# Optimization experiments

Hardware: AMD Instinct MI355X
Metric: run time of the kernel (lower is better)

## Reference

```python
import jax, jax.numpy as jnp
from jax import lax
import numpy as np

D_MODEL = 1024
BATCH = 2
SEQ = 8192
DEPTH = 1
DEC_BATCH = 128
DEC_SEQ = 8
PAST_LEN = 2048
PAGE_SIZE = 128

H_FOX = 8
DH_FOX = 64
FOX_BLOCK = 128
FOX_BIAS_CENTER = 2.0
H_GLA = 4
DK_GLA = 64
DV_GLA = 128
GLA_GATE_RANK = 16
GLA_TAU = 16.0
GLA_CHUNK = 64
N_MEM = 256
H_MEM = 4
DH_MEM = D_MODEL // H_MEM
N_KEYS = 128
N_EXPERTS = N_KEYS * N_KEYS
H_PEER = 8
D_KEY = 256
PEER_TOPK = 16
PEER_BLOCK = 256

EPS = 1e-6
NEG_INF = -1e30
FOX_W = H_FOX * DH_FOX
GLA_KW = H_GLA * DK_GLA
GLA_VW = H_GLA * DV_GLA
MIX_W = FOX_W + GLA_VW
IN_SIZES = (FOX_W, FOX_W, FOX_W, H_FOX, GLA_KW, GLA_KW, GLA_VW, GLA_GATE_RANK, GLA_VW)
D_IN = sum(IN_SIZES)


def rmsnorm(x, g):
    xf = x.astype(jnp.float32)
    y = xf * lax.rsqrt(jnp.mean(xf * xf, axis=-1, keepdims=True) + EPS)
    return (y * g.astype(jnp.float32)).astype(x.dtype)


def mixer_inputs(h, w_in, b_fox_f, w_gla_gate2, b_gla_gate):
    B, L, _ = h.shape
    splits = [int(s) for s in np.cumsum(IN_SIZES)[:-1]]
    fq, fk, fv, ff, gq, gk, gv, gg, gr = jnp.split(h @ w_in, splits, axis=-1)
    fq = fq.reshape(B, L, H_FOX, DH_FOX)
    fk = fk.reshape(B, L, H_FOX, DH_FOX)
    fv = fv.reshape(B, L, H_FOX, DH_FOX)
    logf = jax.nn.log_sigmoid((ff + b_fox_f).astype(jnp.float32))
    gq = gq.reshape(B, L, H_GLA, DK_GLA) * (DK_GLA ** -0.5)
    gk = gk.reshape(B, L, H_GLA, DK_GLA)
    gv = gv.reshape(B, L, H_GLA, DV_GLA)
    z = (gg @ w_gla_gate2 + b_gla_gate).astype(jnp.float32)
    log_a = (jax.nn.log_sigmoid(z) / GLA_TAU).reshape(B, L, H_GLA, DK_GLA)
    return fq, fk, fv, logf, gq, gk, gv, log_a, gr


def fox_prompt(q, k, v, logf):
    B, L, H, Dh = q.shape
    scale = Dh ** -0.5
    c_t = jnp.cumsum(logf, axis=1).transpose(0, 2, 1)
    nb = L // FOX_BLOCK
    qb = q.reshape(B, nb, FOX_BLOCK, H, Dh).transpose(1, 0, 2, 3, 4)
    cb = c_t.reshape(B, H, nb, FOX_BLOCK).transpose(2, 0, 1, 3)
    starts = jnp.arange(nb, dtype=jnp.int32) * FOX_BLOCK
    k_pos = jnp.arange(L, dtype=jnp.int32)

    def block(args):
        qi, ci, s0 = args
        s = jnp.einsum('bqhd,bkhd->bhqk', qi, k).astype(jnp.float32) * scale
        s = s + ci[..., :, None] - c_t[:, :, None, :]
        q_pos = s0 + jnp.arange(FOX_BLOCK, dtype=jnp.int32)
        s = jnp.where(k_pos[None, :] <= q_pos[:, None], s, NEG_INF)
        p = jax.nn.softmax(s, axis=-1).astype(v.dtype)
        return jnp.einsum('bhqk,bkhd->bqhd', p, v)

    o = lax.map(block, (qb, cb, starts))
    return o.transpose(1, 0, 2, 3, 4).reshape(B, L, H * Dh)


def fox_sample(q, k, v, logf, k_past, v_past, logf_past):
    B, L, H, Dh = q.shape
    P = k_past.shape[1]
    scale = Dh ** -0.5
    c_past = jnp.cumsum(logf_past.astype(jnp.float32), axis=1).transpose(0, 2, 1)
    c_new = c_past[:, :, -1:] + jnp.cumsum(logf, axis=1).transpose(0, 2, 1)
    s_past = jnp.einsum('bqhd,bkhd->bhqk', q, k_past).astype(jnp.float32) * scale
    s_past = s_past + c_new[..., :, None] - c_past[:, :, None, :]
    s_new = jnp.einsum('bqhd,bkhd->bhqk', q, k).astype(jnp.float32) * scale
    s_new = s_new + c_new[..., :, None] - c_new[:, :, None, :]
    s_new = jnp.where(jnp.tril(jnp.ones((L, L), dtype=bool)), s_new, NEG_INF)
    p = jax.nn.softmax(jnp.concatenate([s_past, s_new], axis=-1), axis=-1).astype(v.dtype)
    o = jnp.einsum('bhqk,bkhd->bqhd', p[..., :P], v_past) + jnp.einsum('bhqk,bkhd->bqhd', p[..., P:], v)
    return o.reshape(B, L, H * Dh)


def gla_chunk_size(L):
    return GLA_CHUNK if L % GLA_CHUNK == 0 else L


def gla_chunked(q, k, v, log_a, s0, chunk):
    B, L, H, dk = q.shape
    dv = v.shape[-1]
    n = L // chunk

    def blk(t):
        return t.astype(jnp.float32).reshape(B, n, chunk, H, t.shape[-1]).transpose(0, 3, 1, 2, 4)

    q, k, v, la = blk(q), blk(k), blk(v), blk(log_a)
    b = jnp.cumsum(la, axis=3)
    b_last = b[:, :, :, -1:, :]
    q_dec = q * jnp.exp(b)
    att = jnp.einsum('bhncd,bhnsd->bhncs', q_dec, k * jnp.exp(-b))
    att = jnp.where(jnp.tril(jnp.ones((chunk, chunk), dtype=bool)), att, 0.0)
    o_intra = jnp.einsum('bhncs,bhnse->bhnce', att, v)
    chunk_kv = jnp.einsum('bhnsd,bhnse->nbhde', k * jnp.exp(b_last - b), v)
    decay = jnp.exp(b_last[:, :, :, 0, :]).transpose(2, 0, 1, 3)

    def step(S, inp):
        dec, kv = inp
        return dec[..., None] * S + kv, S

    s_final, s_prev = lax.scan(step, s0.astype(jnp.float32), (decay, chunk_kv))
    o_inter = jnp.einsum('bhncd,nbhde->bhnce', q_dec, s_prev)
    o = (o_intra + o_inter).transpose(0, 2, 3, 1, 4).reshape(B, L, H, dv)
    return o, s_final


def mix_out(fox_o, gla_o, gr, g_gla_out, w_out):
    B, L = fox_o.shape[:2]
    gla_n = rmsnorm(gla_o, g_gla_out.reshape(H_GLA, DV_GLA)).reshape(B, L, GLA_VW)
    gla_n = gla_n * jax.nn.silu(gr.astype(jnp.float32))
    merged = jnp.concatenate([fox_o, gla_n.astype(fox_o.dtype)], axis=-1)
    return merged @ w_out


def memory_kv(mem, g_mem, w_mem_k, w_mem_v):
    B, M, _ = mem.shape
    m = rmsnorm(mem, g_mem)
    return (m @ w_mem_k).reshape(B, M, H_MEM, DH_MEM), (m @ w_mem_v).reshape(B, M, H_MEM, DH_MEM)


def cross_attn(h, mk, mv, w_q, w_o):
    B, L, _ = h.shape
    q = (h @ w_q).reshape(B, L, H_MEM, DH_MEM)
    s = jnp.einsum('blhd,bmhd->bhlm', q, mk).astype(jnp.float32) * (DH_MEM ** -0.5)
    p = jax.nn.softmax(s, axis=-1).astype(mv.dtype)
    o = jnp.einsum('bhlm,bmhd->blhd', p, mv).reshape(B, L, H_MEM * DH_MEM)
    return o @ w_o


def peer_ffn(h, w_q, subkeys, u, v):
    shp = h.shape
    hf = h.reshape(-1, shp[-1])
    T = hf.shape[0]
    pad = (-T) % PEER_BLOCK
    hp = jnp.pad(hf, ((0, pad), (0, 0))).reshape(-1, PEER_BLOCK, shp[-1])

    def block(hb):
        q = (hb @ w_q).reshape(PEER_BLOCK, H_PEER, 2, D_KEY // 2)
        s1 = jnp.einsum('thd,kd->thk', q[:, :, 0], subkeys[0]).astype(jnp.float32)
        s2 = jnp.einsum('thd,kd->thk', q[:, :, 1], subkeys[1]).astype(jnp.float32)
        v1, i1 = lax.top_k(s1, PEER_TOPK)
        v2, i2 = lax.top_k(s2, PEER_TOPK)
        cand = (v1[..., :, None] + v2[..., None, :]).reshape(PEER_BLOCK, H_PEER, PEER_TOPK * PEER_TOPK)
        sc, ci = lax.top_k(cand, PEER_TOPK)
        e = (jnp.take_along_axis(i1, ci // PEER_TOPK, axis=-1) * N_KEYS
             + jnp.take_along_axis(i2, ci % PEER_TOPK, axis=-1))
        g = jax.nn.softmax(sc, axis=-1)
        a = jax.nn.gelu(jnp.einsum('thkd,td->thk', u[e], hb).astype(jnp.float32))
        w = (g * a).astype(hb.dtype)
        return jnp.einsum('thk,thkd->td', w, v[e])

    out = lax.map(block, hp).reshape(-1, shp[-1])[:T]
    return out.reshape(shp)


def setup_inputs(seed: int = 0) -> dict:
    key = jax.random.key(seed)
    ks = iter(jax.random.split(key, 32))

    def nrm(shape, scale):
        return jax.random.normal(next(ks), shape, jnp.float32) * scale

    def gain(shape):
        return 1.0 + nrm(shape, 0.02)

    n_pages = PAST_LEN // PAGE_SIZE
    n_pool = (DEC_BATCH * n_pages * 5) // 4
    x_prompt = nrm((BATCH, SEQ, D_MODEL), 1.0)
    x_sample = nrm((DEC_BATCH, DEC_SEQ, D_MODEL), 1.0)
    cache_fox_k = nrm((DEPTH, n_pool, PAGE_SIZE, H_FOX, DH_FOX), 1.0)
    cache_fox_v = nrm((DEPTH, n_pool, PAGE_SIZE, H_FOX, DH_FOX), 1.0)
    cache_fox_logf = jax.nn.log_sigmoid(FOX_BIAS_CENTER + nrm((DEPTH, n_pool, PAGE_SIZE, H_FOX), 1.0))
    state_gla = nrm((DEPTH, DEC_BATCH, H_GLA, DK_GLA, DV_GLA), 1.0)
    cache_mem_k = nrm((DEPTH, DEC_BATCH, N_MEM, H_MEM, DH_MEM), 1.0)
    cache_mem_v = nrm((DEPTH, DEC_BATCH, N_MEM, H_MEM, DH_MEM), 1.0)
    page_table = jax.random.permutation(next(ks), n_pool)[:DEC_BATCH * n_pages]
    page_table = page_table.reshape(DEC_BATCH, n_pages).astype(jnp.int32)
    mem_prompt = nrm((BATCH, N_MEM, D_MODEL), 1.0)
    return {
        'x_prompt': x_prompt,
        'x_sample': x_sample,
        'cache_fox_k': cache_fox_k,
        'cache_fox_v': cache_fox_v,
        'cache_fox_logf': cache_fox_logf,
        'state_gla': state_gla,
        'cache_mem_k': cache_mem_k,
        'cache_mem_v': cache_mem_v,
        'page_table': page_table,
        'mem_prompt': mem_prompt,
        'g_mix': gain((DEPTH, D_MODEL)),
        'w_in': nrm((DEPTH, D_MODEL, D_IN), D_MODEL ** -0.5),
        'b_fox_f': FOX_BIAS_CENTER + nrm((DEPTH, H_FOX), 0.1),
        'w_gla_gate2': nrm((DEPTH, GLA_GATE_RANK, GLA_KW), GLA_GATE_RANK ** -0.5),
        'b_gla_gate': nrm((DEPTH, GLA_KW), 0.1),
        'g_gla_out': gain((DEPTH, GLA_VW)),
        'w_out': nrm((DEPTH, MIX_W, D_MODEL), MIX_W ** -0.5),
        'g_cross': gain((DEPTH, D_MODEL)),
        'g_mem': gain((DEPTH, D_MODEL)),
        'w_mem_k': nrm((DEPTH, D_MODEL, H_MEM * DH_MEM), D_MODEL ** -0.5),
        'w_mem_v': nrm((DEPTH, D_MODEL, H_MEM * DH_MEM), D_MODEL ** -0.5),
        'w_cross_q': nrm((DEPTH, D_MODEL, H_MEM * DH_MEM), D_MODEL ** -0.5),
        'w_cross_o': nrm((DEPTH, H_MEM * DH_MEM, D_MODEL), D_MODEL ** -0.5),
        'g_ffn': gain((DEPTH, D_MODEL)),
        'peer_w_q': nrm((DEPTH, D_MODEL, H_PEER * D_KEY), D_MODEL ** -0.5),
        'peer_subkeys': nrm((DEPTH, 2, N_KEYS, D_KEY // 2), (D_KEY // 2) ** -0.5),
        'peer_u': nrm((DEPTH, N_EXPERTS, D_MODEL), D_MODEL ** -0.5),
        'peer_v': nrm((DEPTH, N_EXPERTS, D_MODEL), D_MODEL ** -0.5),
        'g_final': gain((D_MODEL,)),
    }


def reference(x_prompt, x_sample, cache_fox_k, cache_fox_v, cache_fox_logf, state_gla,
              cache_mem_k, cache_mem_v, page_table, mem_prompt, g_mix, w_in, b_fox_f,
              w_gla_gate2, b_gla_gate, g_gla_out, w_out, g_cross, g_mem, w_mem_k, w_mem_v,
              w_cross_q, w_cross_o, g_ffn, peer_w_q, peer_subkeys, peer_u, peer_v, g_final):
    xp, xs = x_prompt, x_sample
    Bp, Lp = xp.shape[:2]
    Bs, Ls = xs.shape[:2]
    fk_p, fv_p, fl_p, gs_p, mk_p, mv_p = [], [], [], [], [], []
    fk_s, fv_s, fl_s, gs_s = [], [], [], []
# ... rest of the reference not shown
```

## Files before the change

kernel.hip:

```cpp
#define PH_MAX 13
#include <hip/hip_runtime.h>
#include <cstdio>
#include <cstdint>

namespace pg8 {
#define PG8_LAS __attribute__((address_space(3)))
typedef unsigned short bf16_t;
typedef short bf16x8 __attribute__((ext_vector_type(8)));
typedef float f32x4 __attribute__((ext_vector_type(4)));
typedef unsigned u32x4 __attribute__((ext_vector_type(4)));
typedef unsigned u32x2 __attribute__((ext_vector_type(2)));
constexpr int BM = 256, BK = 64, HALF = 128, HTB = HALF * BK * 2  , STAGE_BYTES = 8 * HTB, NXCD = 8, WGM = 8;

__host__ __device__ __forceinline__ int lds_byte(int r, int c) { const int st = (r >> 4) * 2 + (c >> 5), rr = r & 15, cc = c & 31, ob = rr * 64 + cc * 2; return st * 1024 + (ob ^ (((ob >> 9) & 1) << 5)); }
__host__ __device__ __forceinline__ void stage_rc(int b, int& R, int& C) { const int st = b / 1024, sb = b % 1024, swz = sb ^ (((sb >> 9) & 1) << 5); R = (st >> 1) * 16 + swz / 64; C = (st & 1) * 32 + (swz % 64) / 2; }

struct Unit { int pm, pn; };
struct Gemm { const bf16_t* A; const bf16_t* Bt; int lda, ldb, K; };

struct StaticOrder {
    int nM, nN, nwg, G, c;
    __host__ __device__ void init(int M, int N, int G_, int c_) { nM = M / BM; nN = N / BM; nwg = nM * nN; G = G_; c = c_; }
    __host__ __device__ bool next(int i, Unit& u) const {
        const long L = (long)i * G + c; if (L >= nwg) return false;
// ... 681 lines not shown
        const float y0 = o[0] * r * ggo[0] * silu(gr[0]), y1 = o[1] * r * ggo[1] * silu(gr[1]);
        *(unsigned*)((bf16*)(ws + WS_MERGED) + (size_t)(row0 + t) * DM + 512 + h * 128 + 2 * F.lane) = pk2(y0, y1);
    }
    __syncthreads();
}


__device__ __forceinline__ float fexp2(float x) { return __builtin_amdgcn_exp2f(x); }
constexpr float FOX_SKIP = 160.f;


__device__ __forceinline__ void fox_norms_item(const Frame& F, const bf16* QF, const bf16* KF, const float* logf, float* FN, float* LC, float* BT, int item) {
    const int bh = item >> 5, qb = item & 31, b = bh >> 3, h = bh & 7;
    float qm = 0.f, km = 0.f;
    const float* lp = logf + ((size_t)b * SEQ + qb * 256 + 4 * F.lane) * 8 + h;
    const float l0 = lp[0], l1 = lp[8], l2 = lp[16], l3 = lp[24];
#pragma unroll 8
    for (int i = 0; i < 32; ++i) { const size_t row = (size_t)b * SEQ + qb * 256 + i * 8 + (F.lane >> 3);
        const v4u q = *(const v4u*)(QF + row * 512 + h * 64 + (F.lane & 7) * 8), k = *(const v4u*)(KF + row * 512 + h * 64 + (F.lane & 7) * 8); float qs = 0.f, ks = 0.f;
#pragma unroll
        for (int j = 0; j < 4; ++j) { qs += bflo(q[j]) * bflo(q[j]) + bfhi(q[j]) * bfhi(q[j]); ks += bflo(k[j]) * bflo(k[j]) + bfhi(k[j]) * bfhi(k[j]); }
        qs = sum8_f32(qs); ks = sum8_f32(ks);
        qm = fmaxf(qm, qs); km = fmaxf(km, ks); }
#pragma unroll
    for (int o = 1; o < 64; o <<= 1) { qm = fmaxf(qm, __shfl_xor(qm, o)); km = fmaxf(km, __shfl_xor(km, o)); }
    const float c0 = l0, c1 = c0 + l1, c2 = c1 + l2, c3 = c2 + l3; float v = c3;
#pragma unroll
    for (int o = 1; o < 64; o <<= 1) { const float t = __shfl_up(v, o); if (F.lane >= o) v += t; }
    const float ex = v - c3;
    *(f32x4*)(LC + (size_t)bh * SEQ + qb * 256 + 4 * F.lane) = (f32x4){ex + c0, ex + c1, ex + c2, ex + c3};
    if (F.lane == 63) BT[item] = v;
    if (F.lane == 0) { FN[item * 2] = qm; FN[item * 2 + 1] = km; }
}
__device__ __forceinline__ void fox_suffix_item(const Frame& F, const float* cfl, const int* pt, float* SW, float* PTOT, int item) {
    const int bs = item >> 4, p = item & 15; const int pg = __builtin_amdgcn_readfirstlane(pt[item]);
    const f32x4* src = (const f32x4*)(cfl + ((size_t)pg * PAGE + 2 * F.lane) * 8);
    const f32x4 a0 = src[0], a1 = src[1], b0 = src[2], b1 = src[3];
    const float ra[8] = {a0.x, a0.y, a0.z, a0.w, a1.x, a1.y, a1.z, a1.w}, rb[8] = {b0.x, b0.y, b0.z, b0.w, b1.x, b1.y, b1.z, b1.w};
#pragma unroll
    for (int h = 0; h < 8; ++h) {
        const float ps = ra[h] + rb[h]; float v = ps;
#pragma unroll
        for (int o = 1; o < 64; o <<= 1) { const float t = __shfl_down(v, o); if (F.lane + o < 64) v += t; }
        const float exs = v - ps;
        *(f32x2*)(SW + (size_t)(bs * 8 + h) * PASTL + p * PAGE + 2 * F.lane) = (f32x2){exs + rb[h], exs};
        if (F.lane == 0) PTOT[(bs * 8 + h) * NPAGES + p] = v;
    }
}
__device__ __forceinline__ void fox_attn_unit(const Frame& F, const bf16* QF, const bf16* KF, const bf16* VF, const float* LC, const float* BT, const float* FN, bf16* merged, int b, int h, int qb) {
    int tid = F.wave * 64 + lane_id(); asm volatile("" : "+v"(tid));
    const int lane = tid & 63, r32 = lane & 31, hi = lane >> 5, wid = F.wave;
    const size_t rowbase = (size_t)b * SEQ; const int q0 = qb * 256;
    LAS unsigned char* Ks = F.lds; LAS unsigned char* Vs = F.lds + 8192; LAS float* KBs = (LAS float*)(F.lds + 20480); LAS float* WSF = (LAS float*)(F.lds + 20736) + wid * 32;
    const bf16* Qw = QF + (rowbase + q0 + wid * 32 + r32) * 512 + h * 64;
    bf16x8 qr[4];
#pragma unroll
    for (int d0 = 0; d0 < 4; ++d0) qr[d0] = *(const bf16x8*)(Qw + d0 * 16 + hi * 8);
    const float* lcp = LC + (size_t)(b * 8 + h) * SEQ;
    float pbx; { const float btv = (lane < 32) ? BT[(b * 8 + h) * 32 + lane] : 0.f; float v = btv;
#pragma unroll
        for (int o = 1; o < 64; o <<= 1) { const float t = __shfl_up(v, o); if (lane >= o) v += t; }
        pbx = v - btv; }
    const float cref = lcp[q0] + __shfl(pbx, qb);
#define FOX_KB(t_, pos_) (-LOG2E * ((lcp[pos_] + __shfl(pbx, (t_) >> 2)) - cref))
    const int NT = (q0 + 256) / 64;
    int t0 = 0;
    {
        float kn = (lane < 32) ? FN[((b * 8 + h) * 32 + lane) * 2 + 1] : 0.f;
#pragma unroll
        for (int o = 1; o < 64; o <<= 1) kn = fmaxf(kn, __shfl_xor(kn, o));
        const float qk2 = 2.f * sqrtf(FN[((b * 8 + h) * 32 + qb) * 2]) * sqrtf(kn) * 1.01f;
        const int nbefore = q0 / 64;
        int found = -1;
        for (int base = 0; base < nbefore && found < 0; base += 64) {
            const int tl = nbefore - 1 - base - lane;
            const int tlc = tl < 0 ? 0 : tl; const float kbl = -LOG2E * ((lcp[tlc * 64 + 63] + __shfl(pbx, tlc >> 2)) - cref);
            const bool dead = (tl >= 0) && (qk2 + kbl < -FOX_SKIP);
            const unsigned long long bm = __ballot(dead);
            if (bm) found = nbefore - 1 - base - (int)__builtin_ctzll(bm);
        }
        t0 = found + 1;
        t0 = __builtin_amdgcn_readfirstlane(t0);
    }
    const int kkey = tid & 63, kch = tid >> 6, vkey = tid >> 3, vch = tid & 7;
    const bf16* ksrc = KF + (rowbase + kkey) * 512 + h * 64 + kch * 8;
    const bf16* vsrc = VF + (rowbase + vkey) * 512 + h * 64 + vch * 8;
    v4u kreg[2], vreg[2]; float kbreg[2];
#pragma unroll
    for (int hb = 0; hb < 2; ++hb) { const int tt = (t0 + hb < NT) ? t0 + hb : t0;
        kreg[hb] = *(const v4u*)(ksrc + (size_t)tt * 64 * 512); vreg[hb] = *(const v4u*)(vsrc + (size_t)tt * 64 * 512); kbreg[hb] = FOX_KB(tt, tt * 64 + (tid & 63)); }
    float m_run = -INFINITY, l_run = 0.f; f32x16 o0 = {}, o1 = {};
    const int qpos = q0 + wid * 32 + r32;
    const int vbase = (4 * hi + ((lane & 15) >> 2)) * 192 + (16 * ((lane >> 4) & 1) + 4 * (lane & 3)) * 2;
    LAS unsigned char* const Ks0 = Ks; LAS unsigned char* const Vs0 = Vs; LAS float* const KBs0 = KBs;
    __syncthreads();
    for (int t2 = t0; t2 < NT; t2 += 2) {
#pragma unroll
      for (int hb = 0; hb < 2; ++hb) {
        const int t = t2 + hb;
        if (t < NT) {
        LAS unsigned char* const Ks = Ks0 + hb * 28672; LAS unsigned char* const Vs = Vs0 + hb * 28672; LAS float* const KBs = (LAS float*)((LAS unsigned char*)KBs0 + hb * 28672);
        *(LAS v4u*)(Ks + kch * 1024 + kkey * 16) = kreg[hb]; *(LAS v4u*)(Vs + vkey * 192 + vch * 16) = vreg[hb]; if (tid < 64) KBs[tid] = kbreg[hb];
        __syncthreads();
        if (t + 2 < NT) { kreg[hb] = *(const v4u*)(ksrc + (size_t)(t + 2) * 64 * 512); vreg[hb] = *(const v4u*)(vsrc + (size_t)(t + 2) * 64 * 512); kbreg[hb] = FOX_KB(t + 2, (t + 2) * 64 + (tid & 63)); }
        const int k0 = t * 64;
        if (k0 <= q0 + wid * 32 + 31) {
        f32x16 p0, p1;
#pragma unroll
        for (int g = 0; g < 4; ++g) { const f32x4 ba = *(const LAS f32x4*)(KBs + 8 * g + 4 * hi), bb = *(const LAS f32x4*)(KBs + 32 + 8 * g + 4 * hi);
#pragma unroll
            for (int i = 0; i < 4; ++i) { p0[4 * g + i] = ba[i]; p1[4 * g + i] = bb[i]; } }
#pragma unroll
        for (int d0 = 0; d0 < 4; ++d0) {
            const bf16x8 a0 = *(const LAS bf16x8*)(Ks + (2 * d0 + hi) * 1024 + r32 * 16), a1 = *(const LAS bf16x8*)(Ks + (2 * d0 + hi) * 1024 + r32 * 16 + 512);
            p0 = __builtin_amdgcn_mfma_f32_32x32x16_bf16(a0, qr[d0], p0, 0, 0, 0); p1 = __builtin_amdgcn_mfma_f32_32x32x16_bf16(a1, qr[d0], p1, 0, 0, 0);
        }
        if (k0 + 63 > q0 + wid * 32) {
#pragma unroll
            for (int r = 0; r < 16; ++r) { const int key = k0 + crow(r, hi); if (key > qpos) p0[r] = -INFINITY; if (key + 32 > qpos) p1[r] = -INFINITY; }
        }
        float mx = fmaxf(p0[0], p1[0]);
#pragma unroll
        for (int r = 1; r < 16; ++r) mx = fmaxf(mx, fmaxf(p0[r], p1[r]));
        mx = fmaxf(mx, __shfl_xor(mx, 32));
        const float m_new = fmaxf(m_run, mx), alpha = fexp2(m_run - m_new); m_run = m_new;
        float ls = 0.f;
#pragma unroll
        for (int r = 0; r < 16; ++r) { p0[r] = fexp2(p0[r] - m_new); p1[r] = fexp2(p1[r] - m_new); ls += p0[r] + p1[r]; }
        l_run = l_run * alpha + ls;
        if (__ballot(alpha != 1.f) != 0ull) {
            if (hi == 0) WSF[r32] = alpha;
#pragma unroll
            for (int g = 0; g < 4; ++g) { const f32x4 al = *(const LAS f32x4*)(WSF + 8 * g + 4 * hi);
#pragma unroll
                for (int i = 0; i < 4; ++i) { o0[4 * g + i] *= al[i]; o1[4 * g + i] *= al[i]; } }
        }
        v4u pw[4];
#pragma unroll
        for (int j = 0; j < 4; ++j) { pw[0][j] = pg8::cvt_pk_bf16(p0[2 * j], p0[2 * j + 1]); pw[1][j] = pg8::cvt_pk_bf16(p0[8 + 2 * j], p0[8 + 2 * j + 1]);
                                      pw[2][j] = pg8::cvt_pk_bf16(p1[2 * j], p1[2 * j + 1]); pw[3][j] = pg8::cvt_pk_bf16(p1[8 + 2 * j], p1[8 + 2 * j + 1]); }
#pragma unroll
        for (int ks = 0; ks < 4; ++ks) {
            const bf16x8 pa = __builtin_bit_cast(bf16x8, pw[ks]);
#pragma unroll
            for (int d0 = 0; d0 < 2; ++d0) {
                const s16x4 lo = lds_tr16(Vs + vbase + ks * 16 * 192 + d0 * 64), hi4 = lds_tr16(Vs + vbase + ks * 16 * 192 + 8 * 192 + d0 * 64);
                const bf16x8 vb = (bf16x8){lo[0], lo[1], lo[2], lo[3], hi4[0], hi4[1], hi4[2], hi4[3]};
                if (d0 == 0) o0 = __builtin_amdgcn_mfma_f32_32x32x16_bf16(pa, vb, o0, 0, 0, 0); else o1 = __builtin_amdgcn_mfma_f32_32x32x16_bf16(pa, vb, o1, 0, 0, 0);
            }
        }
        }
        }
      }
    }
    l_run += __shfl_xor(l_run, 32);
    if (hi == 0) WSF[r32] = 1.f / l_run;
    bf16* Ow = merged + (rowbase + q0 + wid * 32) * DM + h * 64 + r32;
#pragma unroll
    for (int g = 0; g < 4; ++g) { const f32x4 rl = *(const LAS f32x4*)(WSF + 8 * g + 4 * hi);
#pragma unroll
        for (int i = 0; i < 4; ++i) { const int r = 4 * g + i; const int row = crow(r, hi);
            Ow[(size_t)row * DM] = (bf16)f2bf(o0[r] * rl[i]); Ow[(size_t)row * DM + 32] = (bf16)f2bf(o1[r] * rl[i]); } }
    __syncthreads();
#undef FOX_KB
}

template <int D> struct DecW {
    static constexpr int KS = D / 32;
    static constexpr int LPK = D / 4;
    static constexpr int KPI = 64 / LPK;
    float m[4], l[4]; float o[8][4];
};
template <int D>
__device__ __forceinline__ void dec_init(DecW<D>& w) {
#pragma unroll
    for (int i = 0; i < 4; ++i) { w.m[i] = -INFINITY; w.l[i] = 0.f; }
#pragma unroll
    for (int q = 0; q < 8; ++q)
#pragma unroll
        for (int j = 0; j < 4; ++j) w.o[q][j] = 0.f;
}
template <int D, int NTILE, int MODE>
__device__ __forceinline__ void dec_chunk(DecW<D>& w, const bf16x8 (&qa)[D / 32], const float* Kb, const float* Vb, int stride, const float* bias, float nb, LAS float* PL, int lane) {
    constexpr int KS = D / 32, LPK = D / 4, KPI = 64 / LPK;
    constexpr int NK = (MODE == 1) ? 8 : NTILE * 16, NV = NK / KPI;
    const int key = lane & 15, kq = lane >> 4;
    const unsigned koff = (unsigned)(key * stride + 8 * kq) * 4u;
    const int d4 = lane % LPK, ksub = lane / LPK;
    const unsigned voff = (unsigned)(ksub * stride + 4 * d4) * 4u;
    f32x4 kx[NTILE][2 * KS], vx[NV];
#pragma unroll
    for (int t = 0; t < NTILE; ++t) { const char* kp = (const char*)(Kb + (size_t)t * 16 * stride) + koff;
#pragma unroll
        for (int ks = 0; ks < KS; ++ks) { kx[t][2 * ks] = *(const f32x4*)(kp + 128 * ks); kx[t][2 * ks + 1] = *(const f32x4*)(kp + 128 * ks + 16); } }
    constexpr int NVA = (NV >= 8) ? NV / 2 : NV;
#pragma unroll
    for (int kk = 0; kk < NVA; ++kk) vx[kk] = *(const f32x4*)((const char*)(Vb + (size_t)kk * KPI * stride) + voff);
// ... 392 lines not shown
    float oacc[16];
#pragma unroll
    for (int i = 0; i < 16; ++i) oacc[i] = 0.f;
    const unsigned char* U = ws + WS_U16; const unsigned char* V = ws + WS_V16;
    v4u ub[8], vbA[8], vbB[8];
    const int gbeg = SPLIT ? 8 * half : 0, gend = SPLIT ? 8 * half + 8 : 16;
    const int addr32 = (lane ^ 32) << 2;
#define PEER_LOAD(buf, TAB, g) do { const int kk_ = (g) * 8; const int exs_ = (kk_ < 64) ? ex[0] : ex[1]; \
        _Pragma("unroll") for (int i = 0; i < 8; ++i) { const int e_ = __builtin_amdgcn_readlane(exs_, (kk_ & 63) + i); buf[i] = *(const v4u*)(TAB + (size_t)e_ * DM + 16 * lane); } } while (0)
#define PEER_DOTS(buf, g, wout) do { const int kk_ = (g) * 8; const float gxs_ = (kk_ < 64) ? gx[0] : gx[1]; const float sus_ = (kk_ < 64) ? sux[0] : sux[1]; float av[8]; \
        _Pragma("unroll") for (int i = 0; i < 8; ++i) { float s = 0.f; \
            _Pragma("unroll") for (int q = 0; q < 4; ++q) { const f32x2 lo = __builtin_amdgcn_cvt_pk_f32_fp8((int)buf[i][q], false), hi = __builtin_amdgcn_cvt_pk_f32_fp8((int)buf[i][q], true); \
                s += lo.x * hf[4 * q]; s += lo.y * hf[4 * q + 1]; s += hi.x * hf[4 * q + 2]; s += hi.y * hf[4 * q + 3]; } \
            av[i] = s; } \
        const bool b5 = lane & 32, b4 = lane & 16, b3_ = lane & 8; float bq[4], cq[2], dq; \
        _Pragma("unroll") for (int i = 0; i < 4; ++i) bq[i] = (b5 ? av[4 + i] : av[i]) + __builtin_bit_cast(float, __builtin_amdgcn_ds_bpermute(addr32, __builtin_bit_cast(int, b5 ? av[i] : av[4 + i])));     \
        _Pragma("unroll") for (int i = 0; i < 2; ++i) cq[i] = (b4 ? bq[2 + i] : bq[i]) + xor16_f32(b4 ? bq[i] : bq[2 + i]); \
        dq = (b3_ ? cq[1] : cq[0]) + DPP_F(b3_ ? cq[0] : cq[1], DPP_MIR);        \
        dq = sum8_f32(dq); \
        const int src = (kk_ & 63) + (lane >> 3); \
        wout = __shfl(gxs_, src) * gelu_tanh(dq * __shfl(sus_, src) * rstd2); } while (0)
#define PEER_ACC(buf, wv) do { _Pragma("unroll") for (int i = 0; i < 8; ++i) { const float w = __builtin_bit_cast(float, __builtin_amdgcn_readlane(__builtin_bit_cast(int, wv), 8 * i)); \
        _Pragma("unroll") for (int q = 0; q < 4; ++q) { const f32x2 lo = __builtin_amdgcn_cvt_pk_f32_fp8((int)buf[i][q], false), hi = __builtin_amdgcn_cvt_pk_f32_fp8((int)buf[i][q], true); \
            oacc[4 * q] += w * lo.x; oacc[4 * q + 1] += w * lo.y; oacc[4 * q + 2] += w * hi.x; oacc[4 * q + 3] += w * hi.y; } } } while (0)
    PEER_LOAD(ub, U, gbeg); PEER_LOAD(vbA, V, gbeg);
#pragma unroll 1
    for (int g0 = gbeg; g0 < gend; g0 += 2) {
        float w0, w1;
        PEER_DOTS(ub, g0, w0);
        PEER_LOAD(ub, U, g0 + 1); PEER_LOAD(vbB, V, g0 + 1);
        PEER_ACC(vbA, w0);
        PEER_DOTS(ub, g0 + 1, w1);
        { const int gn = (g0 + 2 < gend) ? g0 + 2 : g0 + 1;
          PEER_LOAD(ub, U, gn); PEER_LOAD(vbA, V, gn); }
        PEER_ACC(vbB, w1);
    }
#undef PEER_LOAD
#undef PEER_DOTS
#undef PEER_ACC
    if (SPLIT) {
        if (half == 1) {
#pragma unroll
            for (int q = 0; q < 4; ++q) *(LAS f32x4*)(PART + 16 * lane + 4 * q) = (f32x4){oacc[4 * q], oacc[4 * q + 1], oacc[4 * q + 2], oacc[4 * q + 3]}; }
        __syncthreads();
        if (half == 1) return;
#pragma unroll
        for (int q = 0; q < 4; ++q) { const f32x4 p = *(const LAS f32x4*)(PART + 16 * lane + 4 * q); oacc[4 * q] += p.x; oacc[4 * q + 1] += p.y; oacc[4 * q + 2] += p.z; oacc[4 * q + 3] += p.w; }
    }
    asm volatile("" : "+s"(row)); const int lane2 = lane_id();
    const f32x4* x2 = (const f32x4*)((const float*)(ws + WS_X2) + (size_t)row * DM) + lane2;
    f32x4 xv[4]; float ss = 0.f;
#pragma unroll
    for (int q = 0; q < 4; ++q) { xv[q] = x2[64 * q]; xv[q].x += oacc[4 * q]; xv[q].y += oacc[4 * q + 1]; xv[q].z += oacc[4 * q + 2]; xv[q].w += oacc[4 * q + 3]; ss += (xv[q].x * xv[q].x + xv[q].y * xv[q].y) + (xv[q].z * xv[q].z + xv[q].w * xv[q].w); }
    const float r = rsqrtf(wave_sum(ss) * (1.f / DM) + EPS);
    const f32x4* gf = (const f32x4*)((const float*)a.in[I_GFIN]) + lane2;
    f32x4* y = (f32x4*)(row < TP ? a.out + O_YP + (size_t)row * DM : a.out + O_YS + (size_t)(row - TP) * DM) + lane2;
#pragma unroll
    for (int q = 0; q < 4; ++q) { const f32x4 g4 = gf[64 * q]; f32x4 o; o.x = xv[q].x * r * g4.x; o.y = xv[q].y * r * g4.y; o.z = xv[q].z * r * g4.z; o.w = xv[q].w * r * g4.w; y[64 * q] = o; }
}
__device__ __forceinline__ void cand_ij(int c, int& ci, int& cj) {
    if (c < 16) { ci = 0; cj = c; } else if (c < 24) { ci = 1; cj = c - 16; } else if (c < 29) { ci = 2; cj = c - 24; } else if (c < 33) { ci = 3; cj = c - 29; }
    else if (c < 36) { ci = 4; cj = c - 33; } else if (c < 38) { ci = 5; cj = c - 36; } else if (c < 40) { ci = 6; cj = c - 38; } else if (c < 42) { ci = 7; cj = c - 40; } else if (c < 50) { ci = c - 34; cj = 0; } else { ci = 0; cj = 0; }
}
__device__ __forceinline__ void peer_phase(const Frame& F, const Args& a) {
    LAS unsigned* TOPS = (LAS unsigned*)F.lds + F.wave * 256;
    LAS unsigned* CT = (LAS unsigned*)F.lds + 8 * 256 + 4 * 1024;
    if (F.tid < 64) { int ci, cj; cand_ij(F.tid, ci, cj); CT[F.tid] = (unsigned)ci | ((unsigned)cj << 8); }
    __syncthreads();
    const int gw = F.vcu * NWAVES + F.wave, NGW = F.G * NWAVES;
    const int nfull = TA / NGW, rem = TA - nfull * NGW;
#pragma unroll 1
    for (int i = 0; i < nfull; ++i) peer_token<false>(F, a, gw + i * NGW, TOPS, CT, 0, nullptr);
    if (rem == 4 * F.G) {
        __syncthreads();
        peer_token<true>(F, a, nfull * NGW + F.vcu * 4 + (F.wave >> 1), TOPS, CT, F.wave & 1, (LAS float*)F.lds + 8 * 256 + (F.wave >> 1) * 1024);
    } else {
        const int row = gw + nfull * NGW; if (row < TA) peer_token<false>(F, a, row, TOPS, CT, 0, nullptr);
    }
}


template <class EpiS>
__device__ __forceinline__ void skinny_tile(const Frame& F, const bf16* A, int lda, const bf16* Bt, int ldb, int tm, int tn, const EpiS& E) {
    const int lane = F.lane, fr = lane & 15, fq = lane >> 4, w = F.wave;
    const bf16* ap = A + (size_t)(tm * 64 + fr) * lda + w * 128 + 8 * fq;
    const bf16* bp = Bt + (size_t)(tn * 64 + fr) * ldb + w * 128 + 8 * fq;
    v4u af[4][4], bfr[4][4];
#pragma unroll
    for (int m = 0; m < 4; ++m)
#pragma unroll
        for (int ks = 0; ks < 4; ++ks) { af[m][ks] = *(const v4u*)(ap + (size_t)(16 * m) * lda + ks * 32); bfr[m][ks] = *(const v4u*)(bp + (size_t)(16 * m) * ldb + ks * 32); }
    f32x4 acc[4][4];
#pragma unroll
    for (int m = 0; m < 4; ++m)
#pragma unroll
        for (int n = 0; n < 4; ++n) acc[m][n] = (f32x4){0.f, 0.f, 0.f, 0.f};
#pragma unroll
    for (int ks = 0; ks < 4; ++ks)
#pragma unroll
        for (int m = 0; m < 4; ++m)
#pragma unroll
            for (int n = 0; n < 4; ++n) acc[m][n] = __builtin_amdgcn_mfma_f32_16x16x32_bf16(__builtin_bit_cast(bf16x8, bfr[n][ks]), __builtin_bit_cast(bf16x8, af[m][ks]), acc[m][n], 0, 0, 0);
    LAS float* PS = (LAS float*)F.lds + w * 4096;
#pragma unroll
    for (int m = 0; m < 4; ++m)
#pragma unroll
        for (int n = 0; n < 4; ++n) *(LAS f32x4*)(PS + (16 * m + fr) * 64 + 4 * ((4 * n + fq) ^ fr)) = acc[m][n];
    lds_barrier();
    {
        const int row = F.tid >> 3, c8 = (F.tid & 7) * 8; const LAS float* PR = (const LAS float*)F.lds + row * 64;
        const int ch0 = 4 * (((F.tid & 7) * 2) ^ (row & 15)), ch1 = 4 * (((F.tid & 7) * 2 + 1) ^ (row & 15));
        f32x4 s0 = *(const LAS f32x4*)(PR + ch0), s1 = *(const LAS f32x4*)(PR + ch1);
#pragma unroll
        for (int ww = 1; ww < 8; ++ww) { s0 += *(const LAS f32x4*)(PR + ww * 4096 + ch0); s1 += *(const LAS f32x4*)(PR + ww * 4096 + ch1); }
        float v[8] = {s0.x, s0.y, s0.z, s0.w, s1.x, s1.y, s1.z, s1.w};
        E(tm * 64 + row, tn * 64 + c8, v, F.tid);
    }
    lds_barrier();
}
struct EpiSk {
    float* d32; int ld32; bf16* d16; int ld16; float sc16;
    const float* res; int ldr;
    const float* gcol; float* ssq; const float* rsq;
    __device__ __forceinline__ void operator()(int row, int col, float (&v)[8], int tid) const {
        if (rsq) { const float rs = rsqrtf(rsq[row] * (1.f / 1024.f) + EPS);
#pragma unroll
            for (int i = 0; i < 8; ++i) v[i] *= rs; }
        if (res) { const f32x4 a = *(const f32x4*)(res + (size_t)row * ldr + col), b = *(const f32x4*)(res + (size_t)row * ldr + col + 4);
            v[0] += a.x; v[1] += a.y; v[2] += a.z; v[3] += a.w; v[4] += b.x; v[5] += b.y; v[6] += b.z; v[7] += b.w; }
        if (d32) { *(f32x4*)(d32 + (size_t)row * ld32 + col) = (f32x4){v[0], v[1], v[2], v[3]}; *(f32x4*)(d32 + (size_t)row * ld32 + col + 4) = (f32x4){v[4], v[5], v[6], v[7]}; }
        if (ssq) { float ss = 0.f;
#pragma unroll
            for (int i = 0; i < 8; ++i) ss += v[i] * v[i];
            ss = sum8_f32(ss);
            if ((tid & 7) == 0) atomicAdd(ssq + row, ss); }
        if (d16) { float w8[8];
#pragma unroll
            for (int i = 0; i < 8; ++i) w8[i] = v[i];
            if (gcol) { const f32x4 a = *(const f32x4*)(gcol + col), b = *(const f32x4*)(gcol + col + 4); w8[0] *= a.x; w8[1] *= a.y; w8[2] *= a.z; w8[3] *= a.w; w8[4] *= b.x; w8[5] *= b.y; w8[6] *= b.z; w8[7] *= b.w; }
            v4u o; o.x = pg8::cvt_pk_bf16(w8[0] * sc16, w8[1] * sc16); o.y = pg8::cvt_pk_bf16(w8[2] * sc16, w8[3] * sc16); o.z = pg8::cvt_pk_bf16(w8[4] * sc16, w8[5] * sc16); o.w = pg8::cvt_pk_bf16(w8[6] * sc16, w8[7] * sc16);
            *(v4u*)(d16 + (size_t)row * ld16 + col) = o; }
    }
};

#define SK_TM16(t) (4 * (((t) >> 5) >> 1) + (((t) & 31) >> 3))
#define SK_TN16(t) (8 * (((t) >> 5) & 1) + ((t) & 7))
#define SK_TM32(t) (4 * ((((t) & 255) >> 5) >> 1) + ((((t) & 31) + 32 * ((t) >> 8)) >> 4))
#define SK_TN32(t) (16 * ((((t) & 255) >> 5) & 1) + ((((t) & 31) + 32 * ((t) >> 8)) & 15))


#ifndef PH_MAX
#define PH_MAX 99
#endif
__global__ void __launch_bounds__(NTHR, 2) mega_fwd(Args args) {
    extern __shared__ __attribute__((aligned(16))) unsigned char lds_raw[];
    Frame F;
    F.lds = (LAS unsigned char*)lds_raw;
    F.wave = __builtin_amdgcn_readfirstlane((int)threadIdx.x >> 6); F.lane = lane_id(); F.tid = F.wave * 64 + F.lane;
    F.G = gridDim.x; { const int bx = blockIdx.x; F.vcu = (F.G % 8 == 0) ? (bx % 8) * (F.G / 8) + bx / 8 : bx; }
    volatile LAS unsigned* MISC = (volatile LAS unsigned*)(F.lds + MISC_OFF);
    LAS unsigned long long* ARGP = (LAS unsigned long long*)(F.lds + ARGS_OFF);
    for (int u = F.tid; u < (LDS_BYTES - LDSCTL_OFF) / 4; u += NTHR) ((LAS unsigned*)(F.lds + LDSCTL_OFF))[u] = 0u;
    __syncthreads();
    if (F.tid == 0) {
        ARGP[0] = (unsigned long long)args.in[0];
        ARGP[1] = (unsigned long long)args.in[1];
        ARGP[2] = (unsigned long long)args.in[2];
        ARGP[3] = (unsigned long long)args.in[3];
        ARGP[4] = (unsigned long long)args.in[4];
        ARGP[5] = (unsigned long long)args.in[5];
        ARGP[6] = (unsigned long long)args.in[6];
        ARGP[7] = (unsigned long long)args.in[7];
        ARGP[8] = (unsigned long long)args.in[8];
        ARGP[9] = (unsigned long long)args.in[9];
        ARGP[10] = (unsigned long long)args.in[10];
        ARGP[11] = (unsigned long long)args.in[11];
        ARGP[12] = (unsigned long long)args.in[12];
        ARGP[13] = (unsigned long long)args.in[13];
        ARGP[14] = (unsigned long long)args.in[14];
        ARGP[15] = (unsigned long long)args.in[15];
        ARGP[16] = (unsigned long long)args.in[16];
        ARGP[17] = (unsigned long long)args.in[17];
        ARGP[18] = (unsigned long long)args.in[18];
        ARGP[19] = (unsigned long long)args.in[19];
        ARGP[20] = (unsigned long long)args.in[20];
// ... 217 lines not shown
```

Baseline: 1.523 ms.

## Swizzle FoX key tile in LDS and stage skinny GEMM operands through LDS

The FoX prefill attention now stores each key tile row-major in LDS with an XOR swizzle on 16-byte chunks, and reads the MFMA operands with the same swizzle. The aim is fewer bank conflicts and global loads that are contiguous along rows. The skinny-tile GEMM now loads A and B with row-contiguous coalesced global reads into per-wave swizzled LDS buffers, in two K halves, then builds the MFMA fragments from LDS. Before, it gathered fragments directly from global memory with strided accesses. This adds LDS traffic and a waitcnt per half, and reuses the LDS region that the partial-sum reduction writes afterward.

```diff
diff --git a/kernel.hip b/kernel.hip
--- a/kernel.hip
+++ b/kernel.hip
@@ -787,7 +787,7 @@
         t0 = found + 1;
         t0 = __builtin_amdgcn_readfirstlane(t0);
     }
-    const int kkey = tid & 63, kch = tid >> 6, vkey = tid >> 3, vch = tid & 7;
+    const int kkey = tid >> 3, kch = tid & 7, vkey = tid >> 3, vch = tid & 7;
     const bf16* ksrc = KF + (rowbase + kkey) * 512 + h * 64 + kch * 8;
     const bf16* vsrc = VF + (rowbase + vkey) * 512 + h * 64 + vch * 8;
     v4u kreg[2], vreg[2]; float kbreg[2];
@@ -805,7 +805,7 @@
         const int t = t2 + hb;
         if (t < NT) {
         LAS unsigned char* const Ks = Ks0 + hb * 28672; LAS unsigned char* const Vs = Vs0 + hb * 28672; LAS float* const KBs = (LAS float*)((LAS unsigned char*)KBs0 + hb * 28672);
-        *(LAS v4u*)(Ks + kch * 1024 + kkey * 16) = kreg[hb]; *(LAS v4u*)(Vs + vkey * 192 + vch * 16) = vreg[hb]; if (tid < 64) KBs[tid] = kbreg[hb];
+        *(LAS v4u*)(Ks + kkey * 128 + ((kch ^ (kkey & 7)) << 4)) = kreg[hb];            *(LAS v4u*)(Vs + vkey * 192 + vch * 16) = vreg[hb]; if (tid < 64) KBs[tid] = kbreg[hb];
         __syncthreads();
         if (t + 2 < NT) { kreg[hb] = *(const v4u*)(ksrc + (size_t)(t + 2) * 64 * 512); vreg[hb] = *(const v4u*)(vsrc + (size_t)(t + 2) * 64 * 512); kbreg[hb] = FOX_KB(t + 2, (t + 2) * 64 + (tid & 63)); }
         const int k0 = t * 64;
@@ -817,7 +817,7 @@
             for (int i = 0; i < 4; ++i) { p0[4 * g + i] = ba[i]; p1[4 * g + i] = bb[i]; } }
 #pragma unroll
         for (int d0 = 0; d0 < 4; ++d0) {
-            const bf16x8 a0 = *(const LAS bf16x8*)(Ks + (2 * d0 + hi) * 1024 + r32 * 16), a1 = *(const LAS bf16x8*)(Ks + (2 * d0 + hi) * 1024 + r32 * 16 + 512);
+            const bf16x8 a0 = *(const LAS bf16x8*)(Ks + r32 * 128 + (((2 * d0 + hi) ^ (r32 & 7)) << 4)), a1 = *(const LAS bf16x8*)(Ks + (r32 + 32) * 128 + (((2 * d0 + hi) ^ (r32 & 7)) << 4));
             p0 = __builtin_amdgcn_mfma_f32_32x32x16_bf16(a0, qr[d0], p0, 0, 0, 0); p1 = __builtin_amdgcn_mfma_f32_32x32x16_bf16(a1, qr[d0], p1, 0, 0, 0);
         }
         if (k0 + 63 > q0 + wid * 32) {
@@ -1376,25 +1376,38 @@
 
 template <class EpiS>
 __device__ __forceinline__ void skinny_tile(const Frame& F, const bf16* A, int lda, const bf16* Bt, int ldb, int tm, int tn, const EpiS& E) {
-    const int lane = F.lane, fr = lane & 15, fq = lane >> 4, w = F.wave;
-    const bf16* ap = A + (size_t)(tm * 64 + fr) * lda + w * 128 + 8 * fq;
-    const bf16* bp = Bt + (size_t)(tn * 64 + fr) * ldb + w * 128 + 8 * fq;
-    v4u af[4][4], bfr[4][4];
+    const int lane = F.lane, fr = lane & 15, fq = lane >> 4, w = F.wave, lr = lane >> 3, lc = lane & 7;
+    LAS unsigned char* SA = F.lds + w * 16384; LAS unsigned char* SB = SA + 8192;
+    const bf16* ag = A + (size_t)(tm * 64 + lr) * lda + w * 128 + 8 * lc;
+    const bf16* bg = Bt + (size_t)(tn * 64 + lr) * ldb + w * 128 + 8 * lc;
+    f32x4 acc[4][4];
 #pragma unroll
     for (int m = 0; m < 4; ++m)
 #pragma unroll
-        for (int ks = 0; ks < 4; ++ks) { af[m][ks] = *(const v4u*)(ap + (size_t)(16 * m) * lda + ks * 32); bfr[m][ks] = *(const v4u*)(bp + (size_t)(16 * m) * ldb + ks * 32); }
-    f32x4 acc[4][4];
-#pragma unroll
-    for (int m = 0; m < 4; ++m)
-#pragma unroll
         for (int n = 0; n < 4; ++n) acc[m][n] = (f32x4){0.f, 0.f, 0.f, 0.f};
-#pragma unroll
-    for (int ks = 0; ks < 4; ++ks)
+    v4u ar[2][8], br[2][8];
+#pragma unroll
+    for (int kh = 0; kh < 2; ++kh)
+#pragma unroll
+        for (int i = 0; i < 8; ++i) { ar[kh][i] = *(const v4u*)(ag + (size_t)(8 * i) * lda + 64 * kh); br[kh][i] = *(const v4u*)(bg + (size_t)(8 * i) * ldb + 64 * kh); }
+#pragma unroll
+    for (int kh = 0; kh < 2; ++kh) {
+#pragma unroll
+        for (int i = 0; i < 8; ++i) { const int row = 8 * i + lr; *(LAS v4u*)(SA + row * 128 + ((lc ^ (row & 7)) << 4)) = ar[kh][i]; *(LAS v4u*)(SB + row * 128 + ((lc ^ (row & 7)) << 4)) = br[kh][i]; }
+        bf16x8 af[4][2], bfr[4][2];
 #pragma unroll
         for (int m = 0; m < 4; ++m)
 #pragma unroll
-            for (int n = 0; n < 4; ++n) acc[m][n] = __builtin_amdgcn_mfma_f32_16x16x32_bf16(__builtin_bit_cast(bf16x8, bfr[n][ks]), __builtin_bit_cast(bf16x8, af[m][ks]), acc[m][n], 0, 0, 0);
+            for (int ks = 0; ks < 2; ++ks) { const int row = 16 * m + fr; const int off = row * 128 + (((4 * ks + fq) ^ (row & 7)) << 4);
+                af[m][ks] = *(const LAS bf16x8*)(SA + off); bfr[m][ks] = *(const LAS bf16x8*)(SB + off); }
+#pragma unroll
+        for (int ks = 0; ks < 2; ++ks)
+#pragma unroll
+            for (int m = 0; m < 4; ++m)
+#pragma unroll
+                for (int n = 0; n < 4; ++n) acc[m][n] = __builtin_amdgcn_mfma_f32_16x16x32_bf16(bfr[n][ks], af[m][ks], acc[m][n], 0, 0, 0);
+        asm volatile("s_waitcnt lgkmcnt(0)" ::: "memory");
+    }
     LAS float* PS = (LAS float*)F.lds + w * 4096;
 #pragma unroll
     for (int m = 0; m < 4; ++m)
```

Result: no change. 1.507 ms (-1.1%).
